# Performance work log

Measured on AMD Instinct MI355X. Metric: run time of the kernel, lower is better.

Reference implementation:

```python
"""Hybrid streaming-encoder trunk: DEPTH layers, each with parallel head groups (Hymba style).

Every layer computes
  h = h + RMSNorm_post(W_o [DiffAttn | GLA | MultiPool](RMSNorm_pre(h) W_in))
  h = h + RMSNorm_post(W_down( GeGLU( causal_dwconv3( RMSNorm_pre(h) W_up ))))
All token mixers are chunk-causal with CHUNK = 64 frames.

Inputs:  x (BATCH, SEQ, D_MODEL) float32 plus per-layer stacked parameters.
Output:  (BATCH, SEQ, D_MODEL).
"""
import math
import jax, jax.numpy as jnp
from jax import lax
import numpy as np

D_MODEL = 4096
BATCH = 2
SEQ = 4096
DEPTH = 2

CHUNK = 64
Q_BLOCK = 128
EPS = 1e-6
A_HEADS = 8
A_DH = 128
A_WIDTH = A_HEADS * 2 * A_DH
B_HEADS = 4
B_DK = 128
B_DV = 256
B_WIDTH = B_HEADS * B_DV
GATE_RANK = 16
GATE_TAU = 16.0
POOL_WINDOWS = (2, 4, 8, 16)
N_POOL = len(POOL_WINDOWS)
POOL_CH = 256
C_WIDTH = N_POOL * POOL_CH
MIX_WIDTH = A_WIDTH + B_WIDTH + C_WIDTH
IN_SIZES = (A_WIDTH, A_WIDTH, A_WIDTH,
            B_HEADS * B_DK, B_HEADS * B_DK,
            B_WIDTH, B_WIDTH,
            GATE_RANK,
            C_WIDTH)
IN_COLS = int(sum(IN_SIZES))
IN_SPLITS = [int(s) for s in np.cumsum(IN_SIZES)[:-1]]
D_FF = 11008
CONV_K = 3


def rmsnorm(x, g):
    xf = x.astype(jnp.float32)
    y = xf * lax.rsqrt(jnp.mean(xf * xf, axis=-1, keepdims=True) + EPS)
    return (y * g.astype(jnp.float32)).astype(x.dtype)


def alibi_slopes(n_heads):
    return 2.0 ** (-8.0 * jnp.arange(1, n_heads + 1, dtype=jnp.float32) / n_heads)


def diff_attention(q, k, v, lam):
    """q, k: (B,S,H,2,DH); v: (B,S,H,2*DH); lam scalar. Block-causal chunk mask + ALiBi."""
    B, S, H = q.shape[0], q.shape[1], q.shape[2]
    E = v.shape[-1]
    scale = 1.0 / math.sqrt(A_DH)
    slopes = alibi_slopes(H)
    kpos = jnp.arange(S)
    kchunk = kpos // CHUNK
    k1, k2 = k[..., 0, :], k[..., 1, :]

    def block(i):
        start = i * Q_BLOCK
        qb = lax.dynamic_slice_in_dim(q, start, Q_BLOCK, axis=1)
        qpos = start + jnp.arange(Q_BLOCK)
        allowed = kchunk[None, :] <= (qpos // CHUNK)[:, None]
        dist = jnp.abs(qpos[:, None] - kpos[None, :]).astype(jnp.float32)
        bias = jnp.where(allowed[None], -slopes[:, None, None] * dist[None], -jnp.inf)

        def probs(qh, kh):
            s = jnp.einsum('bqhd,bkhd->bhqk', qh, kh).astype(jnp.float32) * scale + bias
            return jax.nn.softmax(s, axis=-1)

        attn = probs(qb[..., 0, :], k1) - lam * probs(qb[..., 1, :], k2)
        return jnp.einsum('bhqk,bkhe->bqhe', attn.astype(v.dtype), v)

    out = lax.map(block, jnp.arange(S // Q_BLOCK))
    return out.transpose(1, 0, 2, 3, 4).reshape(B, S, H, E)


def gla(q, k, v, log_a):
    """Chunked gated linear attention. q,k,log_a: (B,S,H,DK); v: (B,S,H,DV). Causal per frame."""
    dtype = v.dtype
    B, S, H, DK = q.shape
    DV = v.shape[-1]
    nc = S // CHUNK

    def to_chunks(t):
        return t.astype(jnp.float32).reshape(B, nc, CHUNK, H, t.shape[-1]).transpose(1, 0, 3, 2, 4)

    causal = jnp.tril(jnp.ones((CHUNK, CHUNK), dtype=bool))

    def step(state, inp):
        qc, kc, vc, gc = inp
        b = jnp.cumsum(gc, axis=2)
        diff = b[:, :, :, None, :] - b[:, :, None, :, :]
        decay = jnp.exp(jnp.where(causal[None, None, :, :, None], diff, -jnp.inf))
        a = jnp.einsum('bhtd,bhsd,bhtsd->bhts', qc, kc, decay)
        o = jnp.einsum('bhts,bhse->bhte', a, vc) + jnp.einsum('bhtd,bhde->bhte', qc * jnp.exp(b), state)
        b_last = b[:, :, -1:, :]
        new_state = jnp.exp(b_last[:, :, 0, :])[..., None] * state + \
            jnp.einsum('bhsd,bhse->bhde', kc * jnp.exp(b_last - b), vc)
        return new_state, o

    init = jnp.zeros((B, H, DK, DV), jnp.float32)
    _, o = lax.scan(step, init, (to_chunks(q), to_chunks(k), to_chunks(v), to_chunks(log_a)))
    return o.transpose(1, 0, 3, 2, 4).reshape(B, S, H, DV).astype(dtype)


def pool_mixer(u, w_pool, scale):
    """u (B,S,C_WIDTH): per group trailing mean over window w minus the token, group linear, channel scale."""
    B, S, _ = u.shape
    uf = u.astype(jnp.float32).reshape(B, S, N_POOL, POOL_CH)
    cs = jnp.concatenate([jnp.zeros((B, 1, N_POOL, POOL_CH), jnp.float32),
                          jnp.cumsum(uf, axis=1)], axis=1)
    hi = jnp.arange(1, S + 1)
    outs = []
    for g, w in enumerate(POOL_WINDOWS):
        lo = jnp.maximum(hi - w, 0)
        cnt = (hi - lo).astype(jnp.float32)
        win_sum = cs[:, 1:, g, :] - jnp.take(cs[:, :, g, :], lo, axis=1)
        outs.append(win_sum / cnt[None, :, None] - uf[:, :, g, :])
    d = jnp.stack(outs, axis=2).astype(u.dtype)
    y = jnp.einsum('bsgc,gcd->bsgd', d, w_pool).reshape(B, S, C_WIDTH)
    return y * scale


def causal_dwconv(z, w, b):
    """z (B,S,C), w (CONV_K,C), b (C): left-padded depthwise conv over positions."""
    S = z.shape[1]
    zp = jnp.pad(z, ((0, 0), (CONV_K - 1, 0), (0, 0)))
    y = b
    for t in range(CONV_K):
        y = y + zp[:, t:t + S] * w[t]
    return y


def setup_inputs(seed: int = 0) -> dict:
    key = jax.random.key(seed)
    ks = jax.random.split(key, 24)
    f32 = jnp.float32
    nrm = lambda k, shape, s: jax.random.normal(k, shape, f32) * s
    gain = lambda k, shape: 1.0 + 0.02 * jax.random.normal(k, shape, f32)
    L = DEPTH
    return {
        "x": nrm(ks[0], (BATCH, SEQ, D_MODEL), 1.0),
        "w_in": nrm(ks[1], (L, D_MODEL, IN_COLS), D_MODEL ** -0.5),
        "w_gate_lr2": nrm(ks[2], (L, GATE_RANK, B_HEADS * B_DK), GATE_RANK ** -0.5),
        "b_gate": nrm(ks[3], (L, B_HEADS * B_DK), 0.1),
        "lam_q1": nrm(ks[4], (L, A_DH), 0.1),
        "lam_k1": nrm(ks[5], (L, A_DH), 0.1),
        "lam_q2": nrm(ks[6], (L, A_DH), 0.1),
        "lam_k2": nrm(ks[7], (L, A_DH), 0.1),
        "g_subln": gain(ks[8], (L, 2 * A_DH)),
        "g_gla": gain(ks[9], (L, B_WIDTH)),
        "w_pool": nrm(ks[10], (L, N_POOL, POOL_CH, POOL_CH), POOL_CH ** -0.5),
        "pool_scale": gain(ks[11], (L, C_WIDTH)),
        "w_o": nrm(ks[12], (L, MIX_WIDTH, D_MODEL), MIX_WIDTH ** -0.5),
        "w_up": nrm(ks[13], (L, D_MODEL, 2 * D_FF), D_MODEL ** -0.5),
        "w_conv": nrm(ks[14], (L, CONV_K, 2 * D_FF), CONV_K ** -0.5),
        "b_conv": nrm(ks[15], (L, 2 * D_FF), 0.01),
        "w_down": nrm(ks[16], (L, D_FF, D_MODEL), D_FF ** -0.5),
        "g_pre_mix": gain(ks[17], (L, D_MODEL)),
        "g_post_mix": gain(ks[18], (L, D_MODEL)),
        "g_pre_ffn": gain(ks[19], (L, D_MODEL)),
        "g_post_ffn": gain(ks[20], (L, D_MODEL)),
    }


def reference(x, w_in, w_gate_lr2, b_gate, lam_q1, lam_k1, lam_q2, lam_k2, g_subln, g_gla,
              w_pool, pool_scale, w_o, w_up, w_conv, b_conv, w_down,
              g_pre_mix, g_post_mix, g_pre_ffn, g_post_ffn):
    B, S, _ = x.shape
    h = x
    for l in range(DEPTH):
        hn = rmsnorm(h, g_pre_mix[l])
        u = hn @ w_in[l]
        qa, ka, va, qb, kb, vb, gb, zlr, uc = jnp.split(u, IN_SPLITS, axis=-1)

        lam_init = 0.8 - 0.6 * math.exp(-0.3 * l)
        lam = (jnp.exp(jnp.sum(lam_q1[l].astype(jnp.float32) * lam_k1[l].astype(jnp.float32)))
               - jnp.exp(jnp.sum(lam_q2[l].astype(jnp.float32) * lam_k2[l].astype(jnp.float32)))
               + lam_init)
        oa = diff_attention(qa.reshape(B, S, A_HEADS, 2, A_DH),
                            ka.reshape(B, S, A_HEADS, 2, A_DH),
                            va.reshape(B, S, A_HEADS, 2 * A_DH), lam)
        oa = (rmsnorm(oa, g_subln[l]) * (1.0 - lam_init)).reshape(B, S, A_WIDTH)

        log_a = jax.nn.log_sigmoid(
            (zlr @ w_gate_lr2[l] + b_gate[l]).astype(jnp.float32)) / GATE_TAU
        ob = gla(qb.reshape(B, S, B_HEADS, B_DK) * (B_DK ** -0.5),
                 kb.reshape(B, S, B_HEADS, B_DK),
                 vb.reshape(B, S, B_HEADS, B_DV),
                 log_a.reshape(B, S, B_HEADS, B_DK))
        ob = rmsnorm(ob, g_gla[l].reshape(B_HEADS, B_DV)).reshape(B, S, B_WIDTH) * jax.nn.silu(gb)

        oc = pool_mixer(uc, w_pool[l], pool_scale[l])

        mix = jnp.concatenate([oa, ob, oc], axis=-1) @ w_o[l]
        h = h + rmsnorm(mix, g_post_mix[l])

        hn = rmsnorm(h, g_pre_ffn[l])
        z = causal_dwconv(hn @ w_up[l], w_conv[l], b_conv[l])
        gate, val = jnp.split(z, 2, axis=-1)
        f = (jax.nn.gelu(gate, approximate=True) * val) @ w_down[l]
        h = h + rmsnorm(f, g_post_ffn[l])
    return h
```

## Files before the change

kernel.hip:

```cpp
#ifndef MK_ONE_LAUNCH
#define MK_ONE_LAUNCH 1
#endif
#include <hip/hip_runtime.h>
#include <stdint.h>
#include <stdio.h>

typedef unsigned short bf16_t;
typedef short bf16x8 __attribute__((ext_vector_type(8)));
typedef float f32x4 __attribute__((ext_vector_type(4)));
typedef float f32x16 __attribute__((ext_vector_type(16)));

constexpr int D = 4096, SEQ = 4096, M = 8192, DEPTH = 2;
constexpr int NIN = 10256, DFF = 11008, NUP = 22016;
constexpr int UNW = 7168, UTW = 3072;
constexpr float EPS = 1e-6f;
constexpr int UN_QA = 0, UN_KA = 2048, UN_QB = 4096, UN_KB = 4608, UN_GB = 5120, UN_UC = 6144;
constexpr int SRC_QA = 0, SRC_KA = 2048, SRC_VA = 4096, SRC_QB = 6144, SRC_KB = 6656, SRC_VB = 7168, SRC_GB = 8192, SRC_ZLR = 9216, SRC_UC = 9232;

constexpr size_t MiB = 1u << 20;
constexpr size_t WS_CTL = 0;
constexpr size_t WS_W0 = 1 * MiB;
constexpr size_t OFF_WN = 0, OFF_WT = 56 * MiB, OFF_WO = 80 * MiB, OFF_WUP = 112 * MiB, OFF_WDN = 284 * MiB, OFF_WP = 370 * MiB, W_LAYER = 371 * MiB;
constexpr size_t WS_HN = WS_W0 + 2 * W_LAYER;
constexpr size_t WS_UN = WS_HN + 64 * MiB;
// ... 209 lines not shown
    DP[(size_t)tok * 1024 + c] = f2bf(s / (float)(t + 1 - lo) - bf2f(UN[(size_t)tok * UNW + UN_UC + c]));
}

__device__ __forceinline__ float gelu_tanh(float x) { const float u = 0.7978845608028654f * (x + 0.044715f * x * x * x); return 0.5f * x * (1.f + tanhf(u)); }
__global__ void k_convglu(const bf16_t* Z, const float* wc, const float* bc, bf16_t* F) {
    const size_t idx = (size_t)blockIdx.x * 256 + threadIdx.x; const int c = (int)(idx % DFF); const size_t tok = idx / DFF; const int t = (int)(tok & (SEQ - 1));
    float gte = bc[c], val = bc[c + DFF];
#pragma unroll
    for (int j = 0; j < 3; ++j) { const int tt = t - 2 + j; if (tt >= 0) { const size_t r = (tok - 2 + j) * (size_t)NUP;
        gte += wc[j * NUP + c] * bf2f(Z[r + c]); val += wc[j * NUP + c + DFF] * bf2f(Z[r + c + DFF]); } }
    F[tok * DFF + c] = f2bf(gelu_tanh(gte) * val);
}


#define LAS __attribute__((address_space(3)))
#define GAS __attribute__((address_space(1)))
typedef unsigned u32x4 __attribute__((ext_vector_type(4)));
typedef unsigned u32x2 __attribute__((ext_vector_type(2)));
typedef float f32x2 __attribute__((ext_vector_type(2)));
typedef GAS unsigned gu32;
#define RLX_AGENT __ATOMIC_RELAXED, __HIP_MEMORY_SCOPE_AGENT
constexpr size_t OFF_WZ = 370 * MiB + 512 * 1024;
constexpr int RING_BYTES = 141312, LDSCTL_OFF = RING_BYTES, MISC_OFF = LDSCTL_OFF + 320, LDS_BYTES = 147456;
constexpr int CW_BAR = 4096;
constexpr size_t CTL_ZERO_BYTES = 64 * 1024;

__device__ __forceinline__ unsigned cvt_pk_bf16(float lo, float hi) { unsigned r; asm volatile("v_cvt_pk_bf16_f32 %0, %1, %2" : "=v"(r) : "v"(lo), "v"(hi)); return r; }

#define XB_TMO      128
#define XB_XCNT(j)  (256  + 64 * (j))
#define XB_XSUB(j)  (1280 + 64 * (j))
#define XB_XGEN(j)  (2304 + 64 * (j))
#define XB_TOP      3328
#define XB_TOPGEN   3392
#define XCD_BAR_WORDS 3456
#define XB_SPIN_CAP (1u << 18)
__device__ __forceinline__ unsigned xb_ld(unsigned* p)              { return __hip_atomic_load(p, __ATOMIC_RELAXED, __HIP_MEMORY_SCOPE_AGENT); }
__device__ __forceinline__ unsigned xb_add(unsigned* p, unsigned v) { return __hip_atomic_fetch_add(p, v, __ATOMIC_RELAXED, __HIP_MEMORY_SCOPE_AGENT); }
__device__ __forceinline__ unsigned xb_xcc_id() { return (unsigned)__builtin_amdgcn_s_getreg((3 << 11) | 20) & 0xFu; }
#define XB_SPIN(cond, bar) do { unsigned _sp = 0; while (cond) { __builtin_amdgcn_s_sleep(1); \
    if ((++_sp & 255u) == 0u) { if (xb_ld(&(bar)[XB_TMO])) break; if (_sp > XB_SPIN_CAP) { atomicAdd(&(bar)[XB_TMO], 1u); break; } } } } while (0)
struct XcdBarrier { unsigned* bar; unsigned x; volatile LAS unsigned* st; };
__device__ __forceinline__ XcdBarrier xcd_barrier_post(unsigned* bar, volatile LAS unsigned* st) {
    XcdBarrier b; b.bar = bar; b.x = xb_xcc_id(); b.st = st;
    if (threadIdx.x == 0) (void)xb_add(&bar[XB_XCNT(b.x)], 1u);
    return b;
}
// ... 227 lines not shown
constexpr size_t GLA_LT = 0, GLA_OI = 64 * MiB, GLA_ST = 96 * MiB, GLA_QT = 128 * MiB, GLA_DEC = 136 * MiB;
__device__ __forceinline__ int crow(int i, int hh) { return (i & 3) + 8 * (i >> 2) + 4 * hh; }
#define MFMA32(a, b, c) __builtin_amdgcn_mfma_f32_32x32x16_bf16((a), (b), (c), 0, 0, 0)
#define WG_BAR() do { asm volatile("s_waitcnt vmcnt(0) lgkmcnt(0)" ::: "memory"); __builtin_amdgcn_s_barrier(); asm volatile("" ::: "memory"); } while (0)

__device__ __forceinline__ f32x16 mma_lds(const LAS bf16_t* A, int pa, const LAS bf16_t* B, int pb, int K, f32x16 acc, int r, int hh) {
    const LAS bf16_t* ap = A + r * pa + 8 * hh; const LAS bf16_t* bp = B + r * pb + 8 * hh;
    for (int k = 0; k < K; k += 16) acc = MFMA32(*(const LAS bf16x8*)(ap + k), *(const LAS bf16x8*)(bp + k), acc);
    return acc;
}

namespace att {
constexpr float LOG2E = 1.4426950408889634f, C1 = 0.08838834764831845f * LOG2E, THRL = 8.f;
constexpr int KP = 528, VP = 144, VBYTES = 256 * VP, KBYTES = 64 * KP, ABUF = VBYTES + KBYTES, XP = 1040;
__device__ __forceinline__ void stage_tile(LAS unsigned char* buf, const char* kt, const char* vt, int wave, int lane) {
    asm volatile("" : "+v"(lane));
#pragma unroll
    for (int i = 0; i < 5; ++i) { const int iv = wave + 8 * i; if (iv < 36) { const unsigned q = iv * 64 + lane, row = q / 9u, cp = q - 9u * row, cc = cp < 8u ? cp : 7u;
        __builtin_amdgcn_global_load_lds((const GAS unsigned*)(vt + (row * (unsigned)(M * 2) + cc * 16u)), (LAS unsigned*)(buf + iv * 1024), 16, 0, 0); } }
#pragma unroll
    for (int i = 0; i < 5; ++i) { const int ik = wave + 8 * i; if (ik < 33) { const unsigned q = ik * 64 + lane, row = q / 33u, cp = q - 33u * row, cc = cp < 32u ? cp : 31u;
        __builtin_amdgcn_global_load_lds((const GAS unsigned*)(kt + (row * (unsigned)(UNW * 2) + cc * 16u)), (LAS unsigned*)(buf + VBYTES + ik * 1024), 16, 0, 0); } }
}
__device__ __forceinline__ void unit(LAS unsigned char* lds, const bf16_t* UN, const bf16_t* UT, bf16_t* MIX, int b, int h, int qb, float lam, const float* gsub, float post_scale, int wave, int lane) {
    const int mp = wave >> 2, wq = wave & 3, r = lane & 31, hh = lane >> 5;
    const int qpos = qb * 128 + wq * 32 + r, cw = (qb * 128 + wq * 32) >> 6, ntile = 2 * qb + 2;
    const float C2 = __uint_as_float((unsigned)(127 - (h + 1)) << 23) * LOG2E;
    const char* kt = (const char*)(UN + (size_t)(b * SEQ) * UNW + UN_KA + h * 256);
    const char* vt = (const char*)(UT + (size_t)(h * 256) * M + (size_t)b * SEQ);
    bf16x8 qf[8];
    { const bf16_t* qp = UN + (size_t)(b * SEQ + qpos) * UNW + UN_QA + h * 256 + mp * 128 + 8 * hh;
#pragma unroll
      for (int kk = 0; kk < 8; ++kk) qf[kk] = *(const bf16x8*)(qp + 16 * kk); }
    f32x16 O[8];
#pragma unroll
    for (int eb = 0; eb < 8; ++eb)
#pragma unroll
        for (int i = 0; i < 16; ++i) O[eb][i] = 0.f;
    float m_ref = -INFINITY, l_acc = 0.f;
    stage_tile(lds, kt, vt, wave, lane);
    const int kbase = VBYTES + r * KP + mp * 256 + hh * 16, vbase = r * VP + hh * 16;
    for (int j = 0; j < ntile; ++j) {
        WG_BAR();
        LAS unsigned char* buf = lds + (j & 1) * ABUF;
        if (j + 1 < ntile) stage_tile(lds + ((j + 1) & 1) * ABUF, kt + (size_t)(j + 1) * 64 * UNW * 2, vt + (size_t)(j + 1) * 128, wave, lane);
        if (j <= cw) {
            const LAS unsigned char* kp = buf + kbase; const LAS unsigned char* vp = buf + vbase;
#pragma unroll
            for (int hf = 0; hf < 2; ++hf) {
                f32x16 p0;
#pragma unroll
                for (int i = 0; i < 16; ++i) p0[i] = 0.f;
#pragma unroll
                for (int kk = 0; kk < 8; ++kk) p0 = MFMA32(*(const LAS bf16x8*)(kp + hf * 32 * KP + kk * 32), qf[kk], p0);
                const float base0 = (float)(qpos - 64 * j - 32 * hf - 4 * hh);
                float pmax = -INFINITY;
#pragma unroll
                for (int i = 0; i < 16; ++i) { const float off = (float)((i & 3) + 8 * (i >> 2));
                    p0[i] = fmaf(p0[i], C1, -C2 * fabsf(base0 - off)); pmax = fmaxf(pmax, p0[i]); }
                { auto rr = __builtin_amdgcn_permlane32_swap(__float_as_uint(pmax), __float_as_uint(pmax), false, false); pmax = fmaxf(__uint_as_float(rr[0]), __uint_as_float(rr[1])); }
                if (!__all(pmax - m_ref <= THRL)) {
                    const float mn = fmaxf(m_ref, pmax), alpha = __builtin_amdgcn_exp2f(m_ref - mn); m_ref = mn; l_acc *= alpha;
#pragma unroll
                    for (int eb = 0; eb < 8; ++eb)
#pragma unroll
                        for (int i = 0; i < 16; ++i) O[eb][i] *= alpha;
                }
                float ps = 0.f;
#pragma unroll
                for (int i = 0; i < 16; ++i) { p0[i] = __builtin_amdgcn_exp2f(p0[i] - m_ref); ps += p0[i]; }
                l_acc += ps;
                bf16x8 pf[2];
#define PK4(P, BASE, OUT) do { const unsigned a0 = cvt_pk_bf16(P[BASE + 0], P[BASE + 1]), a1 = cvt_pk_bf16(P[BASE + 2], P[BASE + 3]); \
    const unsigned b0 = cvt_pk_bf16(P[BASE + 4], P[BASE + 5]), b1 = cvt_pk_bf16(P[BASE + 6], P[BASE + 7]); \
    auto r0 = __builtin_amdgcn_permlane32_swap(a0, b0, false, false); auto r1 = __builtin_amdgcn_permlane32_swap(a1, b1, false, false); \
    u32x4 w = {r0[0], r1[0], r0[1], r1[1]}; OUT = *reinterpret_cast<bf16x8*>(&w); } while (0)
                PK4(p0, 0, pf[0]); PK4(p0, 8, pf[1]);
#undef PK4
#define LDV(EB, S2) (*(const LAS bf16x8*)(vp + (EB) * 32 * VP + (4 * hf + 2 * (S2)) * 16))
                { bf16x8 va[4] = {LDV(0, 0), LDV(0, 1), LDV(1, 0), LDV(1, 1)};
#pragma unroll
                  for (int eb = 0; eb < 8; eb += 2) { bf16x8 vn[4];
                      if (eb < 6) { vn[0] = LDV(eb + 2, 0); vn[1] = LDV(eb + 2, 1); vn[2] = LDV(eb + 3, 0); vn[3] = LDV(eb + 3, 1); }
                      O[eb] = MFMA32(va[0], pf[0], O[eb]); O[eb + 1] = MFMA32(va[2], pf[0], O[eb + 1]); O[eb] = MFMA32(va[1], pf[1], O[eb]); O[eb + 1] = MFMA32(va[3], pf[1], O[eb + 1]);
                      __builtin_amdgcn_sched_barrier(0);
                      if (eb < 6) { va[0] = vn[0]; va[1] = vn[1]; va[2] = vn[2]; va[3] = vn[3]; } } }
#undef LDV
            }
        }
    }
    { auto rr = __builtin_amdgcn_permlane32_swap(__float_as_uint(l_acc), __float_as_uint(l_acc), false, false); l_acc = __uint_as_float(rr[0]) + __uint_as_float(rr[1]); }
    WG_BAR();
    LAS unsigned char* xp = lds + (wq * 32 + r) * XP + hh * 16;
    if (mp == 1) {
        const float inv = lam / l_acc;
#pragma unroll
        for (int eb = 0; eb < 8; ++eb)
#pragma unroll
            for (int g4 = 0; g4 < 4; ++g4) { const f32x4 v = {O[eb][4 * g4] * inv, O[eb][4 * g4 + 1] * inv, O[eb][4 * g4 + 2] * inv, O[eb][4 * g4 + 3] * inv};
                *(LAS f32x4*)(xp + (8 * eb + 2 * g4) * 16) = v; }
    }
    WG_BAR();
    if (mp == 0) {
        const float inv = 1.f / l_acc; float ss = 0.f;
#pragma unroll
        for (int eb = 0; eb < 8; ++eb) {
#pragma unroll
            for (int g4 = 0; g4 < 4; ++g4) { const f32x4 x = *(const LAS f32x4*)(xp + (8 * eb + 2 * g4) * 16);
#pragma unroll
                for (int e = 0; e < 4; ++e) { const float v = O[eb][4 * g4 + e] * inv - x[e]; O[eb][4 * g4 + e] = v; ss += v * v; } }
            asm volatile("" ::: "memory"); }
        { auto rr = __builtin_amdgcn_permlane32_swap(__float_as_uint(ss), __float_as_uint(ss), false, false); ss = __uint_as_float(rr[0]) + __uint_as_float(rr[1]); }
// ... 162 lines not shown
    const int c = lane & 31;
#pragma unroll 8
    for (int i = 0; i < 32; ++i) { const int kk = 2 * i + (lane >> 5); scr[kk * 33 + c] = (c < nvalid) ? W[(size_t)(k0 + kk) * ldw + srccol + c] : 0.f; }
    LDS_WAIT(); asm volatile("" ::: "memory");
    const int c8 = lane & 7;
#pragma unroll
    for (int j = 0; j < 4; ++j) { const int n = (lane >> 3) + 8 * j; const LAS float* s = scr + (8 * c8) * 33 + n;
        u32x4 o; o.x = pk2(s[0 * 33], s[1 * 33]); o.y = pk2(s[2 * 33], s[3 * 33]); o.z = pk2(s[4 * 33], s[5 * 33]); o.w = pk2(s[6 * 33], s[7 * 33]);
        *(u32x4*)(Wt + (size_t)(dstrow + n) * K + k0 + 8 * c8) = o; }
    LDS_WAIT(); asm volatile("" ::: "memory");
}
__device__ __forceinline__ int win_src_col(int d) {
    if (d < 2048) return d + (SRC_QA - 0);
    if (d < 4096) return d + (SRC_KA - 2048);
    if (d < 4608) return d + (SRC_QB - 4096);
    if (d < 5120) return d + (SRC_KB - 4608);
    if (d < 6144) return d + (SRC_GB - 5120);
    if (d < 7168) return d + (SRC_UC - 6144);
    if (d < 9216) return d + (SRC_VA - 7168);
    return d + (SRC_VB - 9216);
}
constexpr int I_IN = 64 * 320, I_Z = 64, I_O = 64 * 128, I_UP = 64 * 688, I_DN = 172 * 128, I_P = 128, I_LAYER = I_IN + I_Z + I_O + I_UP + I_DN + I_P;

__device__ __forceinline__ void norm_row(const float* X, float* H, const float* Y, const float* gpost, const float* gnext, bf16_t* HN, int row, int lane) {
    f32x4 hv[16];
    const f32x4* src = (const f32x4*)((X ? X : H) + (size_t)row * D) + lane;
#pragma unroll
    for (int j = 0; j < 16; ++j) hv[j] = src[64 * j];
    if (Y) {
        const f32x4* yp = (const f32x4*)(Y + (size_t)row * D) + lane;
        f32x4 yv[16]; float s = 0.f;
#pragma unroll
        for (int j = 0; j < 16; ++j) { yv[j] = yp[64 * j]; s += yv[j].x * yv[j].x + yv[j].y * yv[j].y + yv[j].z * yv[j].z + yv[j].w * yv[j].w; }
        const float rs = rsqrtf(wave_sum(s) * (1.f / D) + EPS);
#pragma unroll
        for (int j = 0; j < 16; ++j) { const f32x4 g = ((const f32x4*)gpost)[lane + 64 * j]; hv[j] += yv[j] * rs * g; }
    }
    if (X || Y) {
        f32x4* hp = (f32x4*)(H + (size_t)row * D) + lane;
#pragma unroll
        for (int j = 0; j < 16; ++j) hp[64 * j] = hv[j];
    }
    if (gnext) {
        float s = 0.f;
#pragma unroll
        for (int j = 0; j < 16; ++j) s += hv[j].x * hv[j].x + hv[j].y * hv[j].y + hv[j].z * hv[j].z + hv[j].w * hv[j].w;
        const float rs = rsqrtf(wave_sum(s) * (1.f / D) + EPS);
        u32x2* op = (u32x2*)(HN + (size_t)row * D) + lane;
#pragma unroll
        for (int j = 0; j < 16; ++j) { const f32x4 g = ((const f32x4*)gnext)[lane + 64 * j]; const f32x4 v = hv[j] * rs * g;
            u32x2 o; o.x = cvt_pk_bf16(v.x, v.y); o.y = cvt_pk_bf16(v.z, v.w); op[64 * j] = o; }
    }
}

__device__ __forceinline__ void zlr_rows(const bf16_t* HN, const bf16_t* WZ, float* ZLR, int rb, LAS unsigned char* lds, int tid, int wave, int lane) {
    const int r = lane & 31, h = lane >> 5;
    f32x16 acc;
#pragma unroll
    for (int e = 0; e < 16; ++e) acc[e] = 0.f;
    const bf16_t* ap = HN + (size_t)(rb * 32 + r) * D + wave * 512 + 8 * h;
    const bf16_t* bp = WZ + (size_t)r * D + wave * 512 + 8 * h;
#pragma unroll 8
    for (int k = 0; k < 512; k += 16) acc = __builtin_amdgcn_mfma_f32_32x32x16_bf16(*(const bf16x8*)(ap + k), *(const bf16x8*)(bp + k), acc, 0, 0, 0);
    LAS float* red = (LAS float*)lds;
    if (r < 16) {
#pragma unroll
        for (int e = 0; e < 16; ++e) red[(wave * 32 + (e & 3) + 8 * (e >> 2) + 4 * h) * 16 + r] = acc[e];
    }
    __syncthreads();
    { const int row = tid >> 4, n = tid & 15; float s = 0.f;
#pragma unroll
      for (int w = 0; w < 8; ++w) s += red[(w * 32 + row) * 16 + n];
      ZLR[(size_t)(rb * 32 + row) * 16 + n] = s; }
    __syncthreads();
}

__device__ __forceinline__ float gelu_tanh_fast(float x) { const float u = 1.5957691216057308f * (x + 0.044715f * x * x * x); return x / (1.f + __expf(-u)); }
__device__ __forceinline__ void conv_run(const bf16_t* Z, const float* wc, const float* bc, bf16_t* F, int run, int tid) {
    const size_t t0 = (size_t)run * 32; const bool first = ((run * 32) & (SEQ - 1)) == 0;
    for (int oc = tid; oc < DFF / 8; oc += 512) {
        const int c0 = oc * 8;
        float wg[3][8], wv[3][8], bg[8], bv[8];
#pragma unroll
        for (int j = 0; j < 3; ++j)
#pragma unroll
            for (int q = 0; q < 2; ++q) { const f32x4 a = *(const f32x4*)(wc + (size_t)j * NUP + c0 + 4 * q), b = *(const f32x4*)(wc + (size_t)j * NUP + DFF + c0 + 4 * q);
#pragma unroll
                for (int e = 0; e < 4; ++e) { wg[j][4 * q + e] = a[e]; wv[j][4 * q + e] = b[e]; } }
#pragma unroll
        for (int q = 0; q < 2; ++q) { const f32x4 a = *(const f32x4*)(bc + c0 + 4 * q), b = *(const f32x4*)(bc + DFF + c0 + 4 * q);
#pragma unroll
            for (int e = 0; e < 4; ++e) { bg[4 * q + e] = a[e]; bv[4 * q + e] = b[e]; } }
        float g2[8], g1[8], v2[8], v1[8];
        if (first) {
#pragma unroll
            for (int e = 0; e < 8; ++e) { g2[e] = 0.f; g1[e] = 0.f; v2[e] = 0.f; v1[e] = 0.f; }
        } else {
            const bf16x8 a2 = *(const bf16x8*)(Z + (t0 - 2) * NUP + c0), a1 = *(const bf16x8*)(Z + (t0 - 1) * NUP + c0), b2 = *(const bf16x8*)(Z + (t0 - 2) * NUP + DFF + c0), b1 = *(const bf16x8*)(Z + (t0 - 1) * NUP + DFF + c0);
#pragma unroll
// ... 26 lines not shown
    LAS unsigned char* lds = (LAS unsigned char*)lds_raw;
    volatile LAS unsigned* MISC = (volatile LAS unsigned*)(lds + MISC_OFF);
    volatile LAS unsigned* AP = (volatile LAS unsigned*)(lds + ARGS_OFF);
    const int wave = __builtin_amdgcn_readfirstlane((int)threadIdx.x >> 6);
#define FRESH_TID() int tid = threadIdx.x; asm volatile("" : "+v"(tid)); const int lane = tid & 63
#define P(i) ((const float*)lds_ptr(AP, (i)))
#define WSP() ((unsigned char*)lds_ptr(AP, 22))
    const int G = gridDim.x; const int bx = blockIdx.x; const int vcu = (G % 8 == 0) ? (bx % 8) * (G / 8) + bx / 8 : bx;
    constexpr int lo = LO, hi = HI;
    for (int u = threadIdx.x; u < (LDS_BYTES - LDSCTL_OFF) / 4; u += 512) ((LAS unsigned*)(lds + LDSCTL_OFF))[u] = 0u;
    __syncthreads();
    if (threadIdx.x == 0) {
        volatile LAS unsigned long long* A8 = (volatile LAS unsigned long long*)(lds + ARGS_OFF);
#pragma unroll
        for (int i = 0; i < 21; ++i) A8[i] = (unsigned long long)args.in[i];
        A8[21] = (unsigned long long)args.out; A8[22] = (unsigned long long)args.ws;
    }
    __syncthreads();
    XcdBarrier bar; bar.bar = (unsigned*)(WSP() + WS_CTL) + CW_BAR; bar.x = 0; bar.st = nullptr;
    if (hi - lo > 1) bar = xcd_barrier_post((unsigned*)(WSP() + WS_CTL) + CW_BAR, MISC + 8);
#define IN(k) (lo <= (k) && (k) < hi)
#define BOTH(k) (IN(k) && IN((k) + 1))
#define GRID_BAR(k) do { if (BOTH(k)) xcd_barrier(bar); } while (0)
    const int gw = vcu * 8 + wave, NGW = G * 8;

    if (IN(0)) {
        FRESH_TID();
        unsigned char* ws = WSP();
        LAS float* scr = (LAS float*)(lds + wave * 16384);
        for (int it = gw; it < 2 * I_LAYER; it += NGW) {
            const int l = it >= I_LAYER ? 1 : 0; int r = it - l * I_LAYER;
            unsigned char* wl = ws + WS_W0 + (size_t)l * W_LAYER;
            if (r < I_IN) { const int kb = r / 320, nb = r % 320, d0 = nb * 32; cvt_item(P(1) + (size_t)l * D * NIN, NIN, win_src_col(d0), 32, (bf16_t*)(wl + OFF_WN), D, d0, kb * 64, scr, lane); continue; } r -= I_IN;
            if (r < I_Z) { cvt_item(P(1) + (size_t)l * D * NIN, NIN, SRC_ZLR, 16, (bf16_t*)(wl + OFF_WZ), D, 0, r * 64, scr, lane); continue; } r -= I_Z;
            if (r < I_O) { const int kb = r / 128, nb = r % 128; cvt_item(P(12) + (size_t)l * D * D, D, nb * 32, 32, (bf16_t*)(wl + OFF_WO), D, nb * 32, kb * 64, scr, lane); continue; } r -= I_O;
            if (r < I_UP) { const int kb = r / 688, nb = r % 688; cvt_item(P(13) + (size_t)l * D * NUP, NUP, nb * 32, 32, (bf16_t*)(wl + OFF_WUP), D, nb * 32, kb * 64, scr, lane); continue; } r -= I_UP;
            if (r < I_DN) { const int kb = r / 128, nb = r % 128; cvt_item(P(16) + (size_t)l * DFF * D, D, nb * 32, 32, (bf16_t*)(wl + OFF_WDN), DFF, nb * 32, kb * 64, scr, lane); continue; } r -= I_DN;
            { const int g = r >> 5, kb = (r >> 3) & 3, nb = r & 7; cvt_item(P(10) + ((size_t)l * 4 + g) * 65536, 256, nb * 32, 32, (bf16_t*)(wl + OFF_WP) + (size_t)g * 65536, 256, nb * 32, kb * 64, scr, lane); }
        }
        { const float* x = P(0); float* H = (float*)P(21); const float* g0 = P(17); bf16_t* HN = (bf16_t*)(ws + WS_HN);
          for (int m = gw; m < M; m += NGW) norm_row(x, H, nullptr, nullptr, g0, HN, m, lane); }
        GRID_BAR(0);
    }

    _Pragma("unroll") for (int l = 0; l < DEPTH; ++l) {
        const int pb = 1 + 10 * l;
        if (IN(pb + 0)) {
            unsigned char* ws = WSP(); unsigned char* wl = ws + WS_W0 + (size_t)l * W_LAYER;
            const bf16_t* HN = (const bf16_t*)(ws + WS_HN);
            { pg8::Gemm g; g.A[0] = HN; g.Bt[0] = (const bf16_t*)(wl + OFF_WN); g.A[1] = (const bf16_t*)(wl + OFF_WT); g.Bt[1] = HN; g.lda = D; g.ldb = D; g.K = D;
              pg8::Order2 S; S.nM0 = M / 256; S.nN0 = UNW / 256; S.nM1 = UTW / 256; S.nN1 = M / 256; S.G = G; S.c = bx;
              pg8::EpiBf16 E; E.O[0] = (bf16_t*)(ws + WS_UN); E.ldc[0] = UNW; E.O[1] = (bf16_t*)(ws + WS_UT); E.ldc[1] = M;
              pg8::gemm_phase<pg8::EpiBf16, pg8::Order2, PG8_ALIGN, PG8_SP2>(lds, g, S, E); }
            FRESH_TID();
            for (int rb = bx; rb < M / 32; rb += G) zlr_rows(HN, (const bf16_t*)(wl + OFF_WZ), (float*)(ws + WS_ZLR), rb, lds, tid, wave, lane);
            GRID_BAR(pb + 0);
        }
        if (IN(pb + 1)) {
            FRESH_TID();
            unsigned char* ws = WSP(); unsigned char* gs = ws + WS_GLA;
            const bf16_t* UN = (const bf16_t*)(ws + WS_UN); const bf16_t* UT = (const bf16_t*)(ws + WS_UT); bf16_t* MIX = (bf16_t*)(ws + WS_MIX);
            { const float* w2 = P(2) + (size_t)l * 16 * 512; const float* bgt = P(3) + (size_t)l * 512; const float* ZLR = (const float*)(ws + WS_ZLR);
              FRESH_TID();
              for (int u = vcu; u < 512; u += G) gla::g1_unit(lds, UN, UT, ZLR, w2, bgt, gs, u, tid, wave, lane); }
            { const bf16_t* WP = (const bf16_t*)(ws + WS_W0 + (size_t)l * W_LAYER + OFF_WP); const float* psc = P(11) + (size_t)l * 1024;
              FRESH_TID();
              for (int pu = vcu; pu < 256; pu += G) pool_unit(lds, UN, WP, psc, MIX, pu, tid, wave, lane); }
            { const float lam_init = 0.8f - 0.6f * expf(-0.3f * (float)l);
              float lam = lam_of(P(4) + l * 128, P(5) + l * 128, P(6) + l * 128, P(7) + l * 128, lane, lam_init);
              lam = __uint_as_float(__builtin_amdgcn_readfirstlane(__float_as_uint(lam)));
              const float* gsub = P(8) + l * 256;
              FRESH_TID();
              for (int it = vcu; it < 256; it += G) { const int bh = it >> 4, x = it & 15;
                  att::unit(lds, UN, UT, MIX, bh >> 3, bh & 7, x, lam, gsub, 1.f - lam_init, wave, lane);
                  att::unit(lds, UN, UT, MIX, bh >> 3, bh & 7, 31 - x, lam, gsub, 1.f - lam_init, wave, lane); } }
            GRID_BAR(pb + 1);
        }
        if (IN(pb + 2)) {
            FRESH_TID();
            unsigned char* gs = WSP() + WS_GLA;
            for (int p = vcu * 512 + tid; p < 131072; p += G * 512) gla::g2_scan(gs, p);
            GRID_BAR(pb + 2);
        }
        if (IN(pb + 3)) {
            FRESH_TID();
            unsigned char* ws = WSP(); unsigned char* gs = ws + WS_GLA; const float* gg = P(9) + (size_t)l * 1024;
            for (int u = vcu; u < 512; u += G) gla::g3_unit(lds, (const bf16_t*)(ws + WS_UN), gs, gg, (bf16_t*)(ws + WS_MIX), u, tid, wave, lane);
            GRID_BAR(pb + 3);
        }
        if (IN(pb + 4)) {
            unsigned char* ws = WSP(); unsigned char* wl = ws + WS_W0 + (size_t)l * W_LAYER;
            pg8::Gemm g; g.A[0] = (const bf16_t*)(ws + WS_MIX); g.Bt[0] = (const bf16_t*)(wl + OFF_WO); g.A[1] = g.A[0]; g.Bt[1] = g.Bt[0]; g.lda = D; g.ldb = D; g.K = D;
            pg8::Order2 S; S.nM0 = M / 256; S.nN0 = D / 256; S.nM1 = 0; S.nN1 = 1; S.G = G; S.c = bx;
            pg8::EpiF32 E; E.C = (float*)(ws + WS_Y); E.ldc = D;
            pg8::gemm_phase<pg8::EpiF32, pg8::Order2, PG8_ALIGN, PG8_SP2>(lds, g, S, E);
            GRID_BAR(pb + 4);
        }
        if (IN(pb + 5)) {
            FRESH_TID();
            unsigned char* ws = WSP(); float* H = (float*)P(21); const float* Y = (const float*)(ws + WS_Y); const float* gp = P(18) + (size_t)l * D; const float* gn = P(19) + (size_t)l * D; bf16_t* HN = (bf16_t*)(ws + WS_HN);
            for (int m = gw; m < M; m += NGW) norm_row(nullptr, H, Y, gp, gn, HN, m, lane);
            GRID_BAR(pb + 5);
        }
        if (IN(pb + 6)) {
            unsigned char* ws = WSP(); unsigned char* wl = ws + WS_W0 + (size_t)l * W_LAYER;
            pg8::Gemm g; g.A[0] = (const bf16_t*)(ws + WS_HN); g.Bt[0] = (const bf16_t*)(wl + OFF_WUP); g.A[1] = g.A[0]; g.Bt[1] = g.Bt[0]; g.lda = D; g.ldb = D; g.K = D;
            pg8::Order2 S; S.nM0 = M / 256; S.nN0 = NUP / 256; S.nM1 = 0; S.nN1 = 1; S.G = G; S.c = bx;
            pg8::EpiBf16 E; E.O[0] = (bf16_t*)(ws + WS_Z); E.ldc[0] = NUP; E.O[1] = E.O[0]; E.ldc[1] = NUP;
            pg8::gemm_phase<pg8::EpiBf16, pg8::Order2, PG8_ALIGN, PG8_SP2>(lds, g, S, E);
            GRID_BAR(pb + 6);
        }
        if (IN(pb + 7)) {
            FRESH_TID();
            unsigned char* ws = WSP(); const float* wc = P(14) + (size_t)l * 3 * NUP; const float* bc = P(15) + (size_t)l * NUP;
            for (int run = bx; run < M / 32; run += G) conv_run((const bf16_t*)(ws + WS_Z), wc, bc, (bf16_t*)(ws + WS_F), run, tid);
            GRID_BAR(pb + 7);
        }
        if (IN(pb + 8)) {
            unsigned char* ws = WSP(); unsigned char* wl = ws + WS_W0 + (size_t)l * W_LAYER;
            pg8::Gemm g; g.A[0] = (const bf16_t*)(ws + WS_F); g.Bt[0] = (const bf16_t*)(wl + OFF_WDN); g.A[1] = g.A[0]; g.Bt[1] = g.Bt[0]; g.lda = DFF; g.ldb = DFF; g.K = DFF;
            pg8::Order2 S; S.nM0 = M / 256; S.nN0 = D / 256; S.nM1 = 0; S.nN1 = 1; S.G = G; S.c = bx;
            pg8::EpiF32 E; E.C = (float*)(ws + WS_Y); E.ldc = D;
            pg8::gemm_phase<pg8::EpiF32, pg8::Order2, PG8_ALIGN, PG8_SP2>(lds, g, S, E);
            GRID_BAR(pb + 8);
        }
        if (IN(pb + 9)) {
            FRESH_TID();
            unsigned char* ws = WSP(); float* H = (float*)P(21); const float* Y = (const float*)(ws + WS_Y); const float* gp = P(20) + (size_t)l * D; const float* gn = l + 1 < DEPTH ? P(17) + (size_t)(l + 1) * D : nullptr; bf16_t* HN = (bf16_t*)(ws + WS_HN);
            for (int m = gw; m < M; m += NGW) norm_row(nullptr, H, Y, gp, gn, HN, m, lane);
            GRID_BAR(pb + 9);
        }
    }
#undef IN
#undef BOTH
#undef GRID_BAR
}

static int g_grid = 0;
template <int LO, int HI> static void launch_range(hipStream_t stream, const Args& a) {
    static bool attr = false;
    if (!attr) { if (hipFuncSetAttribute((const void*)fwd<LO, HI>, hipFuncAttributeMaxDynamicSharedMemorySize, LDS_BYTES) != hipSuccess) fprintf(stderr, "kernel_launch: hipFuncSetAttribute failed\n"); attr = true; }
    hipLaunchKernelGGL((fwd<LO, HI>), dim3(g_grid), dim3(512), LDS_BYTES, stream, a);
    const hipError_t le = hipPeekAtLastError();
    if (le != hipSuccess) fprintf(stderr, "kernel_launch: fwd launch [%d,%d) failed: %s\n", LO, HI, hipGetErrorName(le));
}
template <int P> static void launch_each(hipStream_t stream, const Args& a) { if constexpr (P < NPH) { launch_range<P, P + 1>(stream, a); launch_each<P + 1>(stream, a); } }
extern "C" void kernel_launch(void* const* d_in, const int* in_sizes, int n_in, void* d_out, int out_size, void* d_ws, size_t ws_size, hipStream_t stream) {
    if (n_in != 21 || ws_size < WS_END) { fprintf(stderr, "kernel_launch: unexpected n_in %d or ws %zu < %zu\n", n_in, ws_size, (size_t)WS_END); return; }
    if (g_grid == 0) {
        int dev = 0, cus = 0;
        if (hipGetDevice(&dev) != hipSuccess || hipDeviceGetAttribute(&cus, hipDeviceAttributeMultiprocessorCount, dev) != hipSuccess) { fprintf(stderr, "kernel_launch: device query failed\n"); g_grid = -1; return; }
// ... 14 lines not shown
```

Measured before the change: 7.052 ms.

## Skip negligible attention tiles via norm bounds, dynamic queue, bf16 GEMM outputs

Per-tile maximum key norms are computed after the input projection. Each attention unit uses them with its query norm and the ALiBi distance to bound the logits, and skips key tiles that cannot contribute above a threshold. Attention units are now pulled from a global atomic work queue instead of a static interleave. The W_o and W_down GEMMs write bf16 instead of fp32 into Y, which the norm pass reads, halving that traffic at some precision cost. A debug macro for repeating phases is also added, off by default.

```diff
diff --git a/kernel.hip b/kernel.hip
--- a/kernel.hip
+++ b/kernel.hip
@@ -1,5 +1,8 @@
 #ifndef MK_ONE_LAUNCH
 #define MK_ONE_LAUNCH 1
+#endif
+#ifndef MK_DOUBLE_PHASE
+#define MK_DOUBLE_PHASE (-1)
 #endif
 #include <hip/hip_runtime.h>
 #include <stdint.h>
@@ -255,7 +258,7 @@
 #define RLX_AGENT __ATOMIC_RELAXED, __HIP_MEMORY_SCOPE_AGENT
 constexpr size_t OFF_WZ = 370 * MiB + 512 * 1024;
 constexpr int RING_BYTES = 141312, LDSCTL_OFF = RING_BYTES, MISC_OFF = LDSCTL_OFF + 320, LDS_BYTES = 147456;
-constexpr int CW_BAR = 4096;
+constexpr int CW_BAR = 4096, CW_KMAX = 8192, CW_QUEUE = 12288;
 constexpr size_t CTL_ZERO_BYTES = 64 * 1024;
 
 __device__ __forceinline__ unsigned cvt_pk_bf16(float lo, float hi) { unsigned r; asm volatile("v_cvt_pk_bf16_f32 %0, %1, %2" : "=v"(r) : "v"(lo), "v"(hi)); return r; }
@@ -529,9 +532,10 @@
     for (int i = 0; i < 5; ++i) { const int ik = wave + 8 * i; if (ik < 33) { const unsigned q = ik * 64 + lane, row = q / 33u, cp = q - 33u * row, cc = cp < 32u ? cp : 31u;
         __builtin_amdgcn_global_load_lds((const GAS unsigned*)(kt + (row * (unsigned)(UNW * 2) + cc * 16u)), (LAS unsigned*)(buf + VBYTES + ik * 1024), 16, 0, 0); } }
 }
-__device__ __forceinline__ void unit(LAS unsigned char* lds, const bf16_t* UN, const bf16_t* UT, bf16_t* MIX, int b, int h, int qb, float lam, const float* gsub, float post_scale, int wave, int lane) {
+constexpr float TSKIP = 64.f;
+__device__ __forceinline__ void unit(LAS unsigned char* lds, const bf16_t* UN, const bf16_t* UT, bf16_t* MIX, const unsigned* KMAX, int b, int h, int qb, float lam, const float* gsub, float post_scale, int wave, int lane) {
     const int mp = wave >> 2, wq = wave & 3, r = lane & 31, hh = lane >> 5;
-    const int qpos = qb * 128 + wq * 32 + r, cw = (qb * 128 + wq * 32) >> 6, ntile = 2 * qb + 2;
+    const int q0 = qb * 128 + wq * 32, qpos = q0 + r, cw = q0 >> 6;
     const float C2 = __uint_as_float((unsigned)(127 - (h + 1)) << 23) * LOG2E;
     const char* kt = (const char*)(UN + (size_t)(b * SEQ) * UNW + UN_KA + h * 256);
     const char* vt = (const char*)(UT + (size_t)(h * 256) * M + (size_t)b * SEQ);
@@ -539,19 +543,42 @@
     { const bf16_t* qp = UN + (size_t)(b * SEQ + qpos) * UNW + UN_QA + h * 256 + mp * 128 + 8 * hh;
 #pragma unroll
       for (int kk = 0; kk < 8; ++kk) qf[kk] = *(const bf16x8*)(qp + 16 * kk); }
+    unsigned long long mask;
+    { float qs = 0.f;
+#pragma unroll
+      for (int kk = 0; kk < 8; ++kk)
+#pragma unroll
+          for (int e = 0; e < 8; ++e) { const float x = bf2f((bf16_t)qf[kk][e]); qs += x * x; }
+      { auto rr = __builtin_amdgcn_permlane32_swap(__float_as_uint(qs), __float_as_uint(qs), false, false); qs = __uint_as_float(rr[0]) + __uint_as_float(rr[1]); }
+#pragma unroll
+      for (int o = 1; o < 32; o <<= 1) qs = fmaxf(qs, __shfl_xor(qs, o));
+      const float qn = sqrtf(qs) * 1.001f;
+      const float km = __uint_as_float(__hip_atomic_load(KMAX + ((b * 8 + h) * 2 + mp) * 64 + lane, __ATOMIC_RELAXED, __HIP_MEMORY_SCOPE_AGENT)) * 1.001f;
+      const float kcw = __uint_as_float(__builtin_amdgcn_readlane(__float_as_uint(km), cw));
+      const int md = q0 - (64 * lane + 63);
+      const bool need = (lane <= cw) && (C1 * qn * (km + kcw) - C2 * (float)(md > 0 ? md : 0) >= -TSKIP);
+      mask = __ballot(need); }
+    volatile LAS unsigned long long* masks = (volatile LAS unsigned long long*)(lds + LDSCTL_OFF + 512);
+    if (lane == 0) masks[wave] = mask;
     f32x16 O[8];
 #pragma unroll
     for (int eb = 0; eb < 8; ++eb)
 #pragma unroll
         for (int i = 0; i < 16; ++i) O[eb][i] = 0.f;
     float m_ref = -INFINITY, l_acc = 0.f;
-    stage_tile(lds, kt, vt, wave, lane);
+    WG_BAR();
+    unsigned long long rem = 0ull;
+#pragma unroll
+    for (int w = 0; w < 8; ++w) { const unsigned long long mw = masks[w]; rem |= ((unsigned long long)__builtin_amdgcn_readfirstlane((unsigned)(mw >> 32)) << 32) | (unsigned long long)__builtin_amdgcn_readfirstlane((unsigned)mw); }
+    int j = __builtin_ctzll(rem); rem &= rem - 1ull;
+    stage_tile(lds, kt + (size_t)j * 64 * UNW * 2, vt + (size_t)j * 128, wave, lane);
     const int kbase = VBYTES + r * KP + mp * 256 + hh * 16, vbase = r * VP + hh * 16;
-    for (int j = 0; j < ntile; ++j) {
+    for (int it = 0;; ++it) {
         WG_BAR();
-        LAS unsigned char* buf = lds + (j & 1) * ABUF;
-        if (j + 1 < ntile) stage_tile(lds + ((j + 1) & 1) * ABUF, kt + (size_t)(j + 1) * 64 * UNW * 2, vt + (size_t)(j + 1) * 128, wave, lane);
-        if (j <= cw) {
+        LAS unsigned char* buf = lds + (it & 1) * ABUF;
+        const int jn = rem ? __builtin_ctzll(rem) : -1;
+        if (jn >= 0) { rem &= rem - 1ull; stage_tile(lds + ((it + 1) & 1) * ABUF, kt + (size_t)jn * 64 * UNW * 2, vt + (size_t)jn * 128, wave, lane); }
+        if ((mask >> j) & 1ull) {
             const LAS unsigned char* kp = buf + kbase; const LAS unsigned char* vp = buf + vbase;
 #pragma unroll
             for (int hf = 0; hf < 2; ++hf) {
@@ -595,6 +622,8 @@
 #undef LDV
             }
         }
+        if (jn < 0) break;
+        j = jn;
     }
     { auto rr = __builtin_amdgcn_permlane32_swap(__float_as_uint(l_acc), __float_as_uint(l_acc), false, false); l_acc = __uint_as_float(rr[0]) + __uint_as_float(rr[1]); }
     WG_BAR();
@@ -803,16 +832,16 @@
 }
 constexpr int I_IN = 64 * 320, I_Z = 64, I_O = 64 * 128, I_UP = 64 * 688, I_DN = 172 * 128, I_P = 128, I_LAYER = I_IN + I_Z + I_O + I_UP + I_DN + I_P;
 
-__device__ __forceinline__ void norm_row(const float* X, float* H, const float* Y, const float* gpost, const float* gnext, bf16_t* HN, int row, int lane) {
+__device__ __forceinline__ void norm_row(const float* X, float* H, const bf16_t* Y, const float* gpost, const float* gnext, bf16_t* HN, int row, int lane) {
     f32x4 hv[16];
     const f32x4* src = (const f32x4*)((X ? X : H) + (size_t)row * D) + lane;
 #pragma unroll
     for (int j = 0; j < 16; ++j) hv[j] = src[64 * j];
     if (Y) {
-        const f32x4* yp = (const f32x4*)(Y + (size_t)row * D) + lane;
+        const u32x2* yp = (const u32x2*)(Y + (size_t)row * D) + lane;
         f32x4 yv[16]; float s = 0.f;
 #pragma unroll
-        for (int j = 0; j < 16; ++j) { yv[j] = yp[64 * j]; s += yv[j].x * yv[j].x + yv[j].y * yv[j].y + yv[j].z * yv[j].z + yv[j].w * yv[j].w; }
+        for (int j = 0; j < 16; ++j) { const u32x2 w = yp[64 * j]; yv[j] = (f32x4){__uint_as_float(w.x << 16), __uint_as_float(w.x & 0xffff0000u), __uint_as_float(w.y << 16), __uint_as_float(w.y & 0xffff0000u)}; s += yv[j].x * yv[j].x + yv[j].y * yv[j].y + yv[j].z * yv[j].z + yv[j].w * yv[j].w; }
         const float rs = rsqrtf(wave_sum(s) * (1.f / D) + EPS);
 #pragma unroll
         for (int j = 0; j < 16; ++j) { const f32x4 g = ((const f32x4*)gpost)[lane + 64 * j]; hv[j] += yv[j] * rs * g; }
@@ -856,6 +885,24 @@
     __syncthreads();
 }
 
+
+__device__ __forceinline__ void knorm_rows(const bf16_t* UN, unsigned* KMAX, int rb, LAS unsigned char* lds, int tid) {
+    const int row = tid >> 4, hm = tid & 15; const size_t tok = (size_t)rb * 32 + row;
+    const bf16_t* kp = UN + tok * UNW + UN_KA + hm * 128; float s = 0.f;
+#pragma unroll
+    for (int c = 0; c < 16; ++c) { const bf16x8 v = *(const bf16x8*)(kp + 8 * c);
+#pragma unroll
+        for (int e = 0; e < 8; ++e) { const float x = bf2f((bf16_t)v[e]); s += x * x; } }
+    LAS float* red = (LAS float*)lds;
+    red[hm * 33 + row] = sqrtf(s);
+    __syncthreads();
+    if (tid < 16) { float m = 0.f;
+#pragma unroll
+        for (int r2 = 0; r2 < 32; ++r2) m = fmaxf(m, red[tid * 33 + r2]);
+        const int b = (int)(((size_t)rb * 32) >> 12), tile = (int)((((size_t)rb * 32) & (SEQ - 1)) >> 6);
+        __hip_atomic_fetch_max(KMAX + (b * 16 + tid) * 64 + tile, __float_as_uint(m), __ATOMIC_RELAXED, __HIP_MEMORY_SCOPE_AGENT); }
+    __syncthreads();
+}
 __device__ __forceinline__ float gelu_tanh_fast(float x) { const float u = 1.5957691216057308f * (x + 0.044715f * x * x * x); return x / (1.f + __expf(-u)); }
 __device__ __forceinline__ void conv_run(const bf16_t* Z, const float* wc, const float* bc, bf16_t* F, int run, int tid) {
     const size_t t0 = (size_t)run * 32; const bool first = ((run * 32) & (SEQ - 1)) == 0;
@@ -928,9 +975,10 @@
 #define IN(k) (lo <= (k) && (k) < hi)
 #define BOTH(k) (IN(k) && IN((k) + 1))
 #define GRID_BAR(k) do { if (BOTH(k)) xcd_barrier(bar); } while (0)
+#define REP(k) _Pragma("unroll") for (int rep_ = 0; rep_ < ((k) == MK_DOUBLE_PHASE ? 2 : 1); ++rep_)
     const int gw = vcu * 8 + wave, NGW = G * 8;
 
-    if (IN(0)) {
+    if (IN(0)) REP(0) {
         FRESH_TID();
         unsigned char* ws = WSP();
         LAS float* scr = (LAS float*)(lds + wave * 16384);
@@ -951,7 +999,7 @@
 
     _Pragma("unroll") for (int l = 0; l < DEPTH; ++l) {
         const int pb = 1 + 10 * l;
-        if (IN(pb + 0)) {
+        if (IN(pb + 0)) REP(pb + 0) {
             unsigned char* ws = WSP(); unsigned char* wl = ws + WS_W0 + (size_t)l * W_LAYER;
             const bf16_t* HN = (const bf16_t*)(ws + WS_HN);
             { pg8::Gemm g; g.A[0] = HN; g.Bt[0] = (const bf16_t*)(wl + OFF_WN); g.A[1] = (const bf16_t*)(wl + OFF_WT); g.Bt[1] = HN; g.lda = D; g.ldb = D; g.K = D;
@@ -960,9 +1008,10 @@
               pg8::gemm_phase<pg8::EpiBf16, pg8::Order2, PG8_ALIGN, PG8_SP2>(lds, g, S, E); }
             FRESH_TID();
             for (int rb = bx; rb < M / 32; rb += G) zlr_rows(HN, (const bf16_t*)(wl + OFF_WZ), (float*)(ws + WS_ZLR), rb, lds, tid, wave, lane);
+            for (int rb = bx; rb < M / 32; rb += G) knorm_rows((const bf16_t*)(ws + WS_UN), (unsigned*)(ws + WS_CTL) + CW_KMAX + l * 2048, rb, lds, tid);
             GRID_BAR(pb + 0);
         }
-        if (IN(pb + 1)) {
+        if (IN(pb + 1)) REP(pb + 1) {
             FRESH_TID();
             unsigned char* ws = WSP(); unsigned char* gs = ws + WS_GLA;
             const bf16_t* UN = (const bf16_t*)(ws + WS_UN); const bf16_t* UT = (const bf16_t*)(ws + WS_UT); bf16_t* MIX = (bf16_t*)(ws + WS_MIX);
@@ -977,38 +1026,43 @@
               lam = __uint_as_float(__builtin_amdgcn_readfirstlane(__float_as_uint(lam)));
               const float* gsub = P(8) + l * 256;
               FRESH_TID();
-              for (int it = vcu; it < 256; it += G) { const int bh = it >> 4, x = it & 15;
-                  att::unit(lds, UN, UT, MIX, bh >> 3, bh & 7, x, lam, gsub, 1.f - lam_init, wave, lane);
-                  att::unit(lds, UN, UT, MIX, bh >> 3, bh & 7, 31 - x, lam, gsub, 1.f - lam_init, wave, lane); } }
+              unsigned* ctl = (unsigned*)(ws + WS_CTL);
+              for (;;) {
+                  if (tid == 0) MISC[16] = __hip_atomic_fetch_add(ctl + CW_QUEUE + l * 64, 1u, __ATOMIC_RELAXED, __HIP_MEMORY_SCOPE_AGENT);
+                  __syncthreads();
+                  const int idx = __builtin_amdgcn_readfirstlane((int)MISC[16]);
+                  __syncthreads();
+                  if (idx >= 512) break;
+                  att::unit(lds, UN, UT, MIX, ctl + CW_KMAX + l * 2048, idx & 1, 7 - ((idx >> 1) & 7), 31 - (idx >> 4), lam, gsub, 1.f - lam_init, wave, lane); } }
             GRID_BAR(pb + 1);
         }
-        if (IN(pb + 2)) {
+        if (IN(pb + 2)) REP(pb + 2) {
             FRESH_TID();
             unsigned char* gs = WSP() + WS_GLA;
             for (int p = vcu * 512 + tid; p < 131072; p += G * 512) gla::g2_scan(gs, p);
             GRID_BAR(pb + 2);
         }
-        if (IN(pb + 3)) {
+        if (IN(pb + 3)) REP(pb + 3) {
             FRESH_TID();
             unsigned char* ws = WSP(); unsigned char* gs = ws + WS_GLA; const float* gg = P(9) + (size_t)l * 1024;
             for (int u = vcu; u < 512; u += G) gla::g3_unit(lds, (const bf16_t*)(ws + WS_UN), gs, gg, (bf16_t*)(ws + WS_MIX), u, tid, wave, lane);
             GRID_BAR(pb + 3);
         }
-        if (IN(pb + 4)) {
+        if (IN(pb + 4)) REP(pb + 4) {
             unsigned char* ws = WSP(); unsigned char* wl = ws + WS_W0 + (size_t)l * W_LAYER;
             pg8::Gemm g; g.A[0] = (const bf16_t*)(ws + WS_MIX); g.Bt[0] = (const bf16_t*)(wl + OFF_WO); g.A[1] = g.A[0]; g.Bt[1] = g.Bt[0]; g.lda = D; g.ldb = D; g.K = D;
             pg8::Order2 S; S.nM0 = M / 256; S.nN0 = D / 256; S.nM1 = 0; S.nN1 = 1; S.G = G; S.c = bx;
-            pg8::EpiF32 E; E.C = (float*)(ws + WS_Y); E.ldc = D;
-            pg8::gemm_phase<pg8::EpiF32, pg8::Order2, PG8_ALIGN, PG8_SP2>(lds, g, S, E);
+            pg8::EpiBf16 E; E.O[0] = (bf16_t*)(ws + WS_Y); E.ldc[0] = D; E.O[1] = E.O[0]; E.ldc[1] = D;
+            pg8::gemm_phase<pg8::EpiBf16, pg8::Order2, PG8_ALIGN, PG8_SP2>(lds, g, S, E);
             GRID_BAR(pb + 4);
         }
         if (IN(pb + 5)) {
             FRESH_TID();
-            unsigned char* ws = WSP(); float* H = (float*)P(21); const float* Y = (const float*)(ws + WS_Y); const float* gp = P(18) + (size_t)l * D; const float* gn = P(19) + (size_t)l * D; bf16_t* HN = (bf16_t*)(ws + WS_HN);
+            unsigned char* ws = WSP(); float* H = (float*)P(21); const bf16_t* Y = (const bf16_t*)(ws + WS_Y); const float* gp = P(18) + (size_t)l * D; const float* gn = P(19) + (size_t)l * D; bf16_t* HN = (bf16_t*)(ws + WS_HN);
             for (int m = gw; m < M; m += NGW) norm_row(nullptr, H, Y, gp, gn, HN, m, lane);
             GRID_BAR(pb + 5);
         }
-        if (IN(pb + 6)) {
+        if (IN(pb + 6)) REP(pb + 6) {
             unsigned char* ws = WSP(); unsigned char* wl = ws + WS_W0 + (size_t)l * W_LAYER;
             pg8::Gemm g; g.A[0] = (const bf16_t*)(ws + WS_HN); g.Bt[0] = (const bf16_t*)(wl + OFF_WUP); g.A[1] = g.A[0]; g.Bt[1] = g.Bt[0]; g.lda = D; g.ldb = D; g.K = D;
             pg8::Order2 S; S.nM0 = M / 256; S.nN0 = NUP / 256; S.nM1 = 0; S.nN1 = 1; S.G = G; S.c = bx;
@@ -1016,23 +1070,23 @@
             pg8::gemm_phase<pg8::EpiBf16, pg8::Order2, PG8_ALIGN, PG8_SP2>(lds, g, S, E);
             GRID_BAR(pb + 6);
         }
-        if (IN(pb + 7)) {
+        if (IN(pb + 7)) REP(pb + 7) {
             FRESH_TID();
             unsigned char* ws = WSP(); const float* wc = P(14) + (size_t)l * 3 * NUP; const float* bc = P(15) + (size_t)l * NUP;
             for (int run = bx; run < M / 32; run += G) conv_run((const bf16_t*)(ws + WS_Z), wc, bc, (bf16_t*)(ws + WS_F), run, tid);
             GRID_BAR(pb + 7);
         }
-        if (IN(pb + 8)) {
+        if (IN(pb + 8)) REP(pb + 8) {
             unsigned char* ws = WSP(); unsigned char* wl = ws + WS_W0 + (size_t)l * W_LAYER;
             pg8::Gemm g; g.A[0] = (const bf16_t*)(ws + WS_F); g.Bt[0] = (const bf16_t*)(wl + OFF_WDN); g.A[1] = g.A[0]; g.Bt[1] = g.Bt[0]; g.lda = DFF; g.ldb = DFF; g.K = DFF;
             pg8::Order2 S; S.nM0 = M / 256; S.nN0 = D / 256; S.nM1 = 0; S.nN1 = 1; S.G = G; S.c = bx;
-            pg8::EpiF32 E; E.C = (float*)(ws + WS_Y); E.ldc = D;
-            pg8::gemm_phase<pg8::EpiF32, pg8::Order2, PG8_ALIGN, PG8_SP2>(lds, g, S, E);
+            pg8::EpiBf16 E; E.O[0] = (bf16_t*)(ws + WS_Y); E.ldc[0] = D; E.O[1] = E.O[0]; E.ldc[1] = D;
+            pg8::gemm_phase<pg8::EpiBf16, pg8::Order2, PG8_ALIGN, PG8_SP2>(lds, g, S, E);
             GRID_BAR(pb + 8);
         }
         if (IN(pb + 9)) {
             FRESH_TID();
-            unsigned char* ws = WSP(); float* H = (float*)P(21); const float* Y = (const float*)(ws + WS_Y); const float* gp = P(20) + (size_t)l * D; const float* gn = l + 1 < DEPTH ? P(17) + (size_t)(l + 1) * D : nullptr; bf16_t* HN = (bf16_t*)(ws + WS_HN);
+            unsigned char* ws = WSP(); float* H = (float*)P(21); const bf16_t* Y = (const bf16_t*)(ws + WS_Y); const float* gp = P(20) + (size_t)l * D; const float* gn = l + 1 < DEPTH ? P(17) + (size_t)(l + 1) * D : nullptr; bf16_t* HN = (bf16_t*)(ws + WS_HN);
             for (int m = gw; m < M; m += NGW) norm_row(nullptr, H, Y, gp, gn, HN, m, lane);
             GRID_BAR(pb + 9);
         }
```

Measured after the change: 6.837 ms. -3.0%, faster.
